# Kernel optimization log

Measured on AMD Instinct MI355X. Metric: run time of the kernel, lower is better.

The kernel has to match this reference:

```python
"""One inference step (DEPTH layers) of a hybrid decoder with parallel gated token mixers.

Per layer (sandwich RMSNorm around every sub-layer, Conformer-style macaron FFNs):
  x = x + 0.5 * RMSNorm_post(SwiGLU_1(RMSNorm_pre(x)))
  h = RMSNorm(x); u = h @ W_in  (single combined projection, columns partitioned as
      [A_b | A_c | A_x | B_x | B_gate | gate_A | gate_B])
      branch A (short gated conv): yA = W_outA( A_b * dwconv3( A_c * A_x ) )
      branch B (Griffin recurrent block): yB = W_outB( gelu(B_gate) * RG-LRU( dwconv4(B_x) ) )
      m = (sigmoid(gate_A) * yA + sigmoid(gate_B) * yB) @ W_o
  x = x + RMSNorm_post(m)
  x = x + 0.5 * RMSNorm_post(SwiGLU_2(RMSNorm_pre(x)))
16 learned meta tokens are prepended to every prompt sequence and dropped from y_prompt.

Inputs:
  x_prompt      (BATCH, SEQ, D_MODEL)
  x_sample      (DEC_BATCH, DEC_SEQ, D_MODEL)
  state_conv_a  (DEPTH, DEC_BATCH, CONV_A_W-1, D_CONV)  last rows of A_c*A_x (conv-A input)
  state_conv_b  (DEPTH, DEC_BATCH, CONV_B_W-1, D_RNN)   last rows of B_x (conv-B input)
  state_rglru   (DEPTH, DEC_BATCH, D_RNN)               RG-LRU hidden state
  meta_tokens   (N_META, D_MODEL), then per-layer weights with leading DEPTH axis.
Output tuple:
  (y_prompt (BATCH, SEQ, D_MODEL),
   y_sample (DEC_BATCH, DEC_SEQ, D_MODEL),
   new_conv_a_prompt (DEPTH, BATCH, CONV_A_W-1, D_CONV),
   new_conv_b_prompt (DEPTH, BATCH, CONV_B_W-1, D_RNN),
   new_rglru_prompt  (DEPTH, BATCH, D_RNN),
   new_conv_a_sample (DEPTH, DEC_BATCH, CONV_A_W-1, D_CONV),
   new_conv_b_sample (DEPTH, DEC_BATCH, CONV_B_W-1, D_RNN),
   new_rglru_sample  (DEPTH, DEC_BATCH, D_RNN))
"""
import jax, jax.numpy as jnp
from jax import lax

D_MODEL = 1024
BATCH = 8
SEQ = 2048
DEPTH = 1
DEC_BATCH = 128
DEC_SEQ = 1

N_META = 16
D_CONV = D_MODEL
CONV_A_W = 3
D_RNN = D_MODEL
N_RNN_HEADS = 16
RNN_HEAD_DIM = D_RNN // N_RNN_HEADS
CONV_B_W = 4
RG_C = 8.0
D_FF = 2816
D_IN = 3 * D_CONV + 2 * D_RNN + 2 * D_MODEL
EPS = 1e-6


def _rmsnorm(x, g):
    xf = x.astype(jnp.float32)
    y = xf * lax.rsqrt(jnp.mean(xf * xf, axis=-1, keepdims=True) + EPS) * g.astype(jnp.float32)
    return y.astype(x.dtype)


def _swiglu(x, w_gate, w_up, w_down):
    return (jax.nn.silu(x @ w_gate) * (x @ w_up)) @ w_down


def _causal_dwconv(x, buf, w):
    T = x.shape[1]
    K = w.shape[0]
    xp = jnp.concatenate([buf.astype(x.dtype), x], axis=1)
    y = xp[:, 0:T] * w[0]
    for k in range(1, K):
        y = y + xp[:, k:k + T] * w[k]
    return y, xp[:, xp.shape[1] - (K - 1):]


def _rglru(x, h0, w_r, b_r, w_i, b_i, lam):
    Bsz, T, _ = x.shape
    xh = x.reshape(Bsz, T, N_RNN_HEADS, RNN_HEAD_DIM)
    r = jax.nn.sigmoid((jnp.einsum('bthi,hij->bthj', xh, w_r).reshape(Bsz, T, D_RNN) + b_r).astype(jnp.float32))
    i = jax.nn.sigmoid((jnp.einsum('bthi,hij->bthj', xh, w_i).reshape(Bsz, T, D_RNN) + b_i).astype(jnp.float32))
    log_a = -RG_C * r * jax.nn.softplus(-lam.astype(jnp.float32))
    a = jnp.exp(log_a)
    u = jnp.sqrt(-jnp.expm1(2.0 * log_a)) * (i * x.astype(jnp.float32))

    def step(h, au):
        a_t, u_t = au
        h = a_t * h + u_t
        return h, h

    h_last, hs = lax.scan(step, h0, (jnp.swapaxes(a, 0, 1), jnp.swapaxes(u, 0, 1)))
    return jnp.swapaxes(hs, 0, 1).astype(x.dtype), h_last


def _mixer(h, buf_a, buf_b, h0, p):
    u = h @ p['w_in']
    idx = [D_CONV, 2 * D_CONV, 3 * D_CONV, 3 * D_CONV + D_RNN,
           3 * D_CONV + 2 * D_RNN, 3 * D_CONV + 2 * D_RNN + D_MODEL]
    a_b, a_c, a_x, b_x, b_gate, g_a, g_b = jnp.split(u, idx, axis=-1)
    conv_a, new_buf_a = _causal_dwconv(a_c * a_x, buf_a, p['conv_a_w'])
    y_a = (a_b * conv_a) @ p['w_out_a']
    conv_b, new_buf_b = _causal_dwconv(b_x, buf_b, p['conv_b_w'])
    conv_b = conv_b + p['conv_b_b']
    rg, h_last = _rglru(conv_b, h0, p['w_rg_r'], p['b_rg_r'], p['w_rg_i'], p['b_rg_i'], p['rg_lambda'])
    y_b = (jax.nn.gelu(b_gate, approximate=True) * rg) @ p['w_out_b']
    merged = jax.nn.sigmoid(g_a) * y_a + jax.nn.sigmoid(g_b) * y_b
    return merged @ p['w_o'], new_buf_a, new_buf_b, h_last


def _layer(x, buf_a, buf_b, h0, p):
    x = x + 0.5 * _rmsnorm(_swiglu(_rmsnorm(x, p['g_ffn1_pre']), p['w_ffn1_gate'], p['w_ffn1_up'], p['w_ffn1_down']), p['g_ffn1_post'])
    m, nba, nbb, hl = _mixer(_rmsnorm(x, p['g_mix_pre']), buf_a, buf_b, h0, p)
    x = x + _rmsnorm(m, p['g_mix_post'])
    x = x + 0.5 * _rmsnorm(_swiglu(_rmsnorm(x, p['g_ffn2_pre']), p['w_ffn2_gate'], p['w_ffn2_up'], p['w_ffn2_down']), p['g_ffn2_post'])
    return x, nba, nbb, hl


def setup_inputs(seed: int = 0) -> dict:
    key = jax.random.key(seed)
    ks = iter(jax.random.split(key, 40))
    f32 = jnp.float32

    def nrm(shape, scale):
        return jax.random.normal(next(ks), shape, f32) * scale

    def gain(shape):
        return 1.0 + 0.05 * jax.random.normal(next(ks), shape, f32)

    L = DEPTH
    ac = jax.random.uniform(next(ks), (L, D_RNN), f32, 0.9, 0.999)
    a0 = ac ** (1.0 / RG_C)
    lam = jnp.log(a0) - jnp.log1p(-a0)
    return {
        'x_prompt': nrm((BATCH, SEQ, D_MODEL), 1.0),
        'x_sample': nrm((DEC_BATCH, DEC_SEQ, D_MODEL), 1.0),
        'state_conv_a': nrm((L, DEC_BATCH, CONV_A_W - 1, D_CONV), 1.0),
        'state_conv_b': nrm((L, DEC_BATCH, CONV_B_W - 1, D_RNN), 1.0),
        'state_rglru': nrm((L, DEC_BATCH, D_RNN), 0.5),
        'meta_tokens': nrm((N_META, D_MODEL), 1.0),
        'g_ffn1_pre': gain((L, D_MODEL)),
        'g_ffn1_post': gain((L, D_MODEL)),
        'w_ffn1_gate': nrm((L, D_MODEL, D_FF), D_MODEL ** -0.5),
        'w_ffn1_up': nrm((L, D_MODEL, D_FF), D_MODEL ** -0.5),
        'w_ffn1_down': nrm((L, D_FF, D_MODEL), D_FF ** -0.5),
        'g_mix_pre': gain((L, D_MODEL)),
        'g_mix_post': gain((L, D_MODEL)),
        'w_in': nrm((L, D_MODEL, D_IN), D_MODEL ** -0.5),
        'conv_a_w': nrm((L, CONV_A_W, D_CONV), CONV_A_W ** -0.5),
        'w_out_a': nrm((L, D_CONV, D_MODEL), D_CONV ** -0.5),
        'conv_b_w': nrm((L, CONV_B_W, D_RNN), CONV_B_W ** -0.5),
        'conv_b_b': nrm((L, D_RNN), 0.02),
        'w_rg_r': nrm((L, N_RNN_HEADS, RNN_HEAD_DIM, RNN_HEAD_DIM), RNN_HEAD_DIM ** -0.5),
        'b_rg_r': nrm((L, D_RNN), 0.02),
        'w_rg_i': nrm((L, N_RNN_HEADS, RNN_HEAD_DIM, RNN_HEAD_DIM), RNN_HEAD_DIM ** -0.5),
        'b_rg_i': nrm((L, D_RNN), 0.02),
        'rg_lambda': lam,
        'w_out_b': nrm((L, D_RNN, D_MODEL), D_RNN ** -0.5),
        'w_o': nrm((L, D_MODEL, D_MODEL), D_MODEL ** -0.5),
        'g_ffn2_pre': gain((L, D_MODEL)),
        'g_ffn2_post': gain((L, D_MODEL)),
        'w_ffn2_gate': nrm((L, D_MODEL, D_FF), D_MODEL ** -0.5),
        'w_ffn2_up': nrm((L, D_MODEL, D_FF), D_MODEL ** -0.5),
        'w_ffn2_down': nrm((L, D_FF, D_MODEL), D_FF ** -0.5),
    }


def reference(x_prompt, x_sample, state_conv_a, state_conv_b, state_rglru, meta_tokens,
              g_ffn1_pre, g_ffn1_post, w_ffn1_gate, w_ffn1_up, w_ffn1_down,
              g_mix_pre, g_mix_post, w_in, conv_a_w, w_out_a, conv_b_w, conv_b_b,
              w_rg_r, b_rg_r, w_rg_i, b_rg_i, rg_lambda, w_out_b, w_o,
              g_ffn2_pre, g_ffn2_post, w_ffn2_gate, w_ffn2_up, w_ffn2_down):
    Bp = x_prompt.shape[0]
    meta = jnp.broadcast_to(meta_tokens.astype(x_prompt.dtype)[None], (Bp, N_META, D_MODEL))
    xp = jnp.concatenate([meta, x_prompt], axis=1)
    xs = x_sample
    pa, pb, ph, sa, sb, sh = [], [], [], [], [], []
    for l in range(DEPTH):
        p = {
            'g_ffn1_pre': g_ffn1_pre[l], 'g_ffn1_post': g_ffn1_post[l],
            'w_ffn1_gate': w_ffn1_gate[l], 'w_ffn1_up': w_ffn1_up[l], 'w_ffn1_down': w_ffn1_down[l],
            'g_mix_pre': g_mix_pre[l], 'g_mix_post': g_mix_post[l], 'w_in': w_in[l],
            'conv_a_w': conv_a_w[l], 'w_out_a': w_out_a[l], 'conv_b_w': conv_b_w[l], 'conv_b_b': conv_b_b[l],
            'w_rg_r': w_rg_r[l], 'b_rg_r': b_rg_r[l], 'w_rg_i': w_rg_i[l], 'b_rg_i': b_rg_i[l],
            'rg_lambda': rg_lambda[l], 'w_out_b': w_out_b[l], 'w_o': w_o[l],
            'g_ffn2_pre': g_ffn2_pre[l], 'g_ffn2_post': g_ffn2_post[l],
            'w_ffn2_gate': w_ffn2_gate[l], 'w_ffn2_up': w_ffn2_up[l], 'w_ffn2_down': w_ffn2_down[l],
        }
        za = jnp.zeros((Bp, CONV_A_W - 1, D_CONV), xp.dtype)
        zb = jnp.zeros((Bp, CONV_B_W - 1, D_RNN), xp.dtype)
        zh = jnp.zeros((Bp, D_RNN), jnp.float32)
        xp, nba, nbb, nh = _layer(xp, za, zb, zh, p)
        pa.append(nba.astype(state_conv_a.dtype))
        pb.append(nbb.astype(state_conv_b.dtype))
        ph.append(nh.astype(state_rglru.dtype))
        xs, nba, nbb, nh = _layer(xs, state_conv_a[l], state_conv_b[l], state_rglru[l].astype(jnp.float32), p)
        sa.append(nba.astype(state_conv_a.dtype))
        sb.append(nbb.astype(state_conv_b.dtype))
        sh.append(nh.astype(state_rglru.dtype))
    y_prompt = xp[:, N_META:]
    y_sample = xs
    return (y_prompt, y_sample, jnp.stack(pa), jnp.stack(pb), jnp.stack(ph), jnp.stack(sa), jnp.stack(sb), jnp.stack(sh))
```

## Files before the change

kernel.hip:

```cpp
#include <hip/hip_runtime.h>
#include <hip/hip_cooperative_groups.h>
#include <cstdio>
namespace cg = cooperative_groups;

#ifndef REP_MASK
#define REP_MASK 0
#endif
#ifndef SINGLE_LAUNCH
#define SINGLE_LAUNCH 1
#endif

#define LAS __attribute__((address_space(3)))
typedef unsigned short bf16_t;
typedef short bf16x8 __attribute__((ext_vector_type(8)));
typedef float f32x4 __attribute__((ext_vector_type(4)));
typedef unsigned u32x4 __attribute__((ext_vector_type(4)));
typedef unsigned u32x2 __attribute__((ext_vector_type(2)));

constexpr int D = 1024, DFF = 2816, DIN = 7168;
constexpr int NB = 8, SEQ = 2048, NMETA = 16, TP = SEQ + NMETA;
constexpr int MP = NB * TP;
constexpr int NS = 128;
constexpr int M = MP + NS;
constexpr int CHUNK = 48, NCH = TP / CHUNK;
// ... 137 lines not shown
            PG8_STAGE(PG8_SB(0, 1), b2 + hstep, voffB);
            PG8_WAIT_V(6); PG8_BAR; PG8_MMA(1, 1, At, B1); PG8_BAR;
            PG8_LDB(B0, 1, 0); PG8_SCHED; PG8_LDA(At, 1, 0); PG8_STAGE(PG8_SA(0, 1), a2 + hstep, voffA);
            PG8_WAIT_L(8); PG8_BAR; PG8_WAIT_L(0); PG8_MMA(0, 0, At, B0); PG8_BAR; PG8_SCHED;
            PG8_LDB(B1, 1, 1); PG8_STAGE(PG8_SB(1, 0), b3, voffB);
            PG8_BAR; PG8_WAIT_L(0); PG8_MMA(0, 1, At, B1); PG8_BAR;
            PG8_LDA(At, 1, 1); PG8_STAGE(PG8_SA(1, 0), a3, voffA);
            PG8_BAR; PG8_WAIT_L(0); PG8_MMA(1, 0, At, B0); PG8_BAR; PG8_SCHED;
            PG8_STAGE(PG8_SB(1, 1), b3 + hstep, voffB);
            PG8_WAIT_V(6); PG8_BAR; PG8_MMA(1, 1, At, B1); PG8_BAR;
        }
        E(acc, cur, wr, wc, fr, fq);
        if (!has_next) break;
#pragma unroll
        for (int a = 0; a < 2; ++a)
#pragma unroll
            for (int b = 0; b < 2; ++b)
#pragma unroll
                for (int m = 0; m < 4; ++m)
#pragma unroll
                    for (int n = 0; n < 2; ++n) acc[a][b][m][n] = (f32x4){0.f, 0.f, 0.f, 0.f};
        cur = nxt; cA = nA; cB = nB; nt = cur.nk; ++ui;
    }
    PG8_WAIT_V(0);
    if (wr == 0) PG8_BAR;
    PG8_BAR;
#undef PG8_SA
#undef PG8_SB
#undef PG8_STAGE
#undef PG8_LDA
#undef PG8_LDB
#undef PG8_MMA
#undef PG8_WAIT_V
#undef PG8_WAIT_L
#undef PG8_BAR
#undef PG8_SCHED
}

struct EpiBF {
    static constexpr bool PERM = true;
    bf16_t* O; size_t zO; float* P; int nz;
    __device__ __forceinline__ void operator()(const f32x4 (&acc)[2][2][4][2], const Unit& u, int wr, int wc, int fr, int fq) const {
        const int col0 = u.pn * BM + wc * 32 + 8 * fq;
        if (u.part < 0) {
            const int row0 = u.pm * BM + wr * 64 + fr; bf16_t* base = O + (size_t)u.z * zO;
#pragma unroll
            for (int ai = 0; ai < 2; ++ai)
#pragma unroll
                for (int m = 0; m < 4; ++m) { bf16_t* rowp = base + (size_t)(row0 + ai * HALF + m * 16) * D + col0;
#pragma unroll
                    for (int bj = 0; bj < 2; ++bj) { const f32x4 v0 = acc[ai][bj][m][0], v1 = acc[ai][bj][m][1];
                        u32x4 w; w.x = cvt_pk_bf16(v0[0], v0[1]); w.y = cvt_pk_bf16(v0[2], v0[3]); w.z = cvt_pk_bf16(v1[0], v1[1]); w.w = cvt_pk_bf16(v1[2], v1[3]);
                        *(u32x4*)(rowp + bj * HALF) = w; } }
        } else {
            const int row0 = wr * 64 + fr; float* base = P + (size_t)(u.part * nz + u.z) * (BM * D);
#pragma unroll
            for (int ai = 0; ai < 2; ++ai)
#pragma unroll
                for (int m = 0; m < 4; ++m) { float* rowp = base + (size_t)(row0 + ai * HALF + m * 16) * D + col0;
#pragma unroll
                    for (int bj = 0; bj < 2; ++bj) { *(f32x4*)(rowp + bj * HALF) = acc[ai][bj][m][0]; *(f32x4*)(rowp + bj * HALF + 4) = acc[ai][bj][m][1]; } }
        }
    }
};
struct EpiGU {
    static constexpr bool PERM = true;
    bf16_t* O; bool dry;
    __device__ __forceinline__ void operator()(const f32x4 (&acc)[2][2][4][2], const Unit& u, int wr, int wc, int fr, int fq) const {
        if (dry) return;
        const int row0 = u.pm * BM + wr * 64 + fr, col0 = u.pn * HALF + wc * 32 + 8 * fq;
#pragma unroll
        for (int ai = 0; ai < 2; ++ai)
#pragma unroll
            for (int m = 0; m < 4; ++m) { bf16_t* rowp = O + (size_t)(row0 + ai * HALF + m * 16) * DFF + col0;
                float v[8];
#pragma unroll
                for (int n = 0; n < 2; ++n)
#pragma unroll
                    for (int j = 0; j < 4; ++j) { const float gt = acc[ai][0][m][n][j], up = acc[ai][1][m][n][j]; v[n * 4 + j] = gt * sigm(gt) * up; }
                u32x4 w; w.x = cvt_pk_bf16(v[0], v[1]); w.y = cvt_pk_bf16(v[2], v[3]); w.z = cvt_pk_bf16(v[4], v[5]); w.w = cvt_pk_bf16(v[6], v[7]);
                *(u32x4*)rowp = w; }
    }
};
struct EpiIN {
    static constexpr bool PERM = true;
    bf16_t* U;
    __device__ __forceinline__ void operator()(const f32x4 (&acc)[2][2][4][2], const Unit& u, int wr, int wc, int fr, int fq) const {
        const int row0 = u.pm * BM + wr * 64 + fr;
        if (u.pn >= 4 && u.pn < 12) {
            const int col0 = (u.pn - 4) * HALF + wc * 32 + 8 * fq; bf16_t* base = U + 2 * SLOT;
#pragma unroll
            for (int ai = 0; ai < 2; ++ai)
#pragma unroll
                for (int m = 0; m < 4; ++m) { bf16_t* rowp = base + (size_t)(row0 + ai * HALF + m * 16) * D + col0;
                    const f32x4 v0 = acc[ai][0][m][0] * acc[ai][1][m][0], v1 = acc[ai][0][m][1] * acc[ai][1][m][1];
                    u32x4 w; w.x = cvt_pk_bf16(v0[0], v0[1]); w.y = cvt_pk_bf16(v0[2], v0[3]); w.z = cvt_pk_bf16(v1[0], v1[1]); w.w = cvt_pk_bf16(v1[2], v1[3]);
                    *(u32x4*)rowp = w; }
        } else {
            int slot, ct; if (u.pn < 4) { slot = 0; ct = u.pn; } else { const int sg = (u.pn - 12) >> 2; slot = sg == 0 ? 3 : (sg == 1 ? 1 : sg + 2); ct = (u.pn - 12) & 3; }
            const int col0 = ct * BM + wc * 32 + 8 * fq; bf16_t* base = U + (size_t)slot * SLOT;
#pragma unroll
            for (int ai = 0; ai < 2; ++ai)
#pragma unroll
                for (int m = 0; m < 4; ++m) { bf16_t* rowp = base + (size_t)(row0 + ai * HALF + m * 16) * D + col0;
#pragma unroll
                    for (int bj = 0; bj < 2; ++bj) { const f32x4 v0 = acc[ai][bj][m][0], v1 = acc[ai][bj][m][1];
                        u32x4 w; w.x = cvt_pk_bf16(v0[0], v0[1]); w.y = cvt_pk_bf16(v0[2], v0[3]); w.z = cvt_pk_bf16(v1[0], v1[1]); w.w = cvt_pk_bf16(v1[2], v1[3]);
                        *(u32x4*)(rowp + bj * HALF) = w; } }
        }
    }
};
}

__device__ __forceinline__ int conv_map(int mode, int n) {
    if (mode == 0) return n;
    if (mode == 1) return 256 * (n >> 7) + (n & 127);
    if (mode == 2) return 256 * (n >> 7) + 128 + (n & 127);
    const int seg = n >> 10, j = n & 1023;
    if (seg == 0) return j;
    if (seg == 1) return 1024 + 256 * (j >> 7) + (j & 127);
    if (seg == 2) return 1024 + 256 * (j >> 7) + 128 + (j & 127);
    return 3072 + (seg - 3) * 1024 + j;
}
struct ConvE { const float* src; bf16_t* dst; const float* gk; int K, N, mode, t; };
__device__ __forceinline__ bool conv_decode(const Params& p, int set, int T, ConvE& e) {
    if (set < 2) {
        const int a = set ? 27 : 8; const float* gk = p.in[set ? 25 : 6];
        if (T < 704)       { e.src = p.in[a];     e.dst = (bf16_t*)(p.ws + WS_WGU); e.gk = gk;      e.K = 1024; e.N = 2816; e.mode = 1; e.t = T; }
        else if (T < 1408) { e.src = p.in[a + 1]; e.dst = (bf16_t*)(p.ws + WS_WGU); e.gk = gk;      e.K = 1024; e.N = 2816; e.mode = 2; e.t = T - 704; }
        else if (T < 2112) { e.src = p.in[a + 2]; e.dst = (bf16_t*)(p.ws + WS_WD);  e.gk = nullptr; e.K = 2816; e.N = 1024; e.mode = 0; e.t = T - 1408; }
        else return false;
    } else {
        if (T < 1792)      { e.src = p.in[13]; e.dst = (bf16_t*)(p.ws + WS_WIN); e.gk = p.in[11]; e.K = 1024; e.N = 7168; e.mode = 3; e.t = T; }
        else if (T < 2048) { e.src = p.in[15]; e.dst = (bf16_t*)(p.ws + WS_WOAB); e.gk = nullptr; e.K = 1024; e.N = 1024; e.mode = 0; e.t = T - 1792; }
        else if (T < 2304) { e.src = p.in[23]; e.dst = (bf16_t*)(p.ws + WS_WOAB + (size_t)1024 * 1024 * 2); e.gk = nullptr; e.K = 1024; e.N = 1024; e.mode = 0; e.t = T - 2048; }
        else if (T < 2560) { e.src = p.in[24]; e.dst = (bf16_t*)(p.ws + WS_WO);  e.gk = nullptr;  e.K = 1024; e.N = 1024; e.mode = 0; e.t = T - 2304; }
        else return false;
    }
    return true;
}
__device__ __forceinline__ void conv_load(const ConvE& e, int tid, f32x4& v0, f32x4& v1) {
    const int ntn = e.N >> 6; const int tk = e.t / ntn, tn = e.t - tk * ntn;
    const float* s0 = e.src + (size_t)(tk * 64 + (tid >> 4)) * e.N + tn * 64 + (tid & 15) * 4;
    v0 = *(const f32x4*)s0; v1 = *(const f32x4*)(s0 + (size_t)32 * e.N);
}
__device__ __forceinline__ void conv_emit(const ConvE& e, int tid, const f32x4& v0, const f32x4& v1, LAS float* sl) {
    const int ntn = e.N >> 6; const int tk = e.t / ntn, tn = e.t - tk * ntn; const int k0 = tk * 64, n0 = tn * 64;
    { LAS float* d = sl + (tid >> 4) * 65 + (tid & 15) * 4; d[0] = v0[0]; d[1] = v0[1]; d[2] = v0[2]; d[3] = v0[3]; d += 32 * 65; d[0] = v1[0]; d[1] = v1[1]; d[2] = v1[2]; d[3] = v1[3]; }
    __syncthreads();
    const int n = tid >> 3, ko = (tid & 7) * 8;
    float f[8];
#pragma unroll
    for (int i = 0; i < 8; ++i) f[i] = sl[(ko + i) * 65 + n];
    if (e.gk) {
        const f32x4 g0 = *(const f32x4*)(e.gk + k0 + ko), g1 = *(const f32x4*)(e.gk + k0 + ko + 4);
#pragma unroll
        for (int i = 0; i < 4; ++i) { f[i] *= g0[i]; f[4 + i] *= g1[i]; }
    }
    u32x4 w; w.x = cvt_pk_bf16(f[0], f[1]); w.y = cvt_pk_bf16(f[2], f[3]); w.z = cvt_pk_bf16(f[4], f[5]); w.w = cvt_pk_bf16(f[6], f[7]);
    *(u32x4*)(e.dst + (size_t)conv_map(e.mode, n0 + n) * e.K + k0 + ko) = w;
    __syncthreads();
}
__device__ __forceinline__ void convert_set(const Params& p, int set, LAS unsigned char* lds, int tid) {
    ConvE e, en; f32x4 v0, v1, n0 = {0.f, 0.f, 0.f, 0.f}, n1 = {0.f, 0.f, 0.f, 0.f};
    int T = blockIdx.x;
    bool have = conv_decode(p, set, T, e);
    if (have) conv_load(e, tid, v0, v1);
    while (have) {
        T += gridDim.x;
        const bool hn = conv_decode(p, set, T, en);
        if (hn) conv_load(en, tid, n0, n1);
        conv_emit(e, tid, v0, v1, (LAS float*)lds);
        e = en; v0 = n0; v1 = n1; have = hn;
    }
}

__device__ __forceinline__ void norm_phase(const Params& p, int mode, int tid, bool dry, int nsplit) {
    const int lane = tid & 63, gw = blockIdx.x * 8 + (tid >> 6), nw = gridDim.x * 8;
    const float* gpost = mode == 1 ? p.in[7] : (mode == 2 ? p.in[12] : p.in[26]);
    const float cc = mode == 2 ? 1.0f : 0.5f;
    const bf16_t* Yb = (const bf16_t*)(p.ws + WS_Y); const float* PY = (const float*)(p.ws + WS_PY); bf16_t* H = (bf16_t*)(p.ws + WS_H); float* SC = (float*)(p.ws + WS_SC);
    for (int r = gw; r < M; r += nw) {
        f32x4 xv[4];
        if (mode == 0) {
            const float* xin = x0row(p, r);
#pragma unroll
            for (int q = 0; q < 4; ++q) xv[q] = *(const f32x4*)(xin + lane * 4 + 256 * q);
        } else {
            const float sc = SC[r];
#pragma unroll
            for (int q = 0; q < 4; ++q) { const u32x2 w = *(const u32x2*)(H + (size_t)r * D + lane * 4 + 256 * q); xv[q] = (f32x4){bflo(w.x), bfhi(w.x), bflo(w.y), bfhi(w.y)} * sc; }
            f32x4 yv[4]; float ss = 0.f;
            if (r < MAINR) {
#pragma unroll
                for (int q = 0; q < 4; ++q) { const u32x2 w = *(const u32x2*)(Yb + (size_t)r * D + lane * 4 + 256 * q); yv[q] = (f32x4){bflo(w.x), bfhi(w.x), bflo(w.y), bfhi(w.y)}; }
            } else {
#pragma unroll
                for (int q = 0; q < 4; ++q) yv[q] = (f32x4){0.f, 0.f, 0.f, 0.f};
                for (int ks = 0; ks < nsplit; ++ks) {
#pragma unroll
                    for (int q = 0; q < 4; ++q) yv[q] += *(const f32x4*)(PY + ((size_t)ks * 256 + (r - MAINR)) * D + lane * 4 + 256 * q);
                }
            }
#pragma unroll
            for (int q = 0; q < 4; ++q) ss += yv[q][0] * yv[q][0] + yv[q][1] * yv[q][1] + yv[q][2] * yv[q][2] + yv[q][3] * yv[q][3];
            ss = wave_sum(ss, lane);
            const float rs = cc * rsqrtf(ss * (1.0f / D) + EPS);
#pragma unroll
            for (int q = 0; q < 4; ++q) xv[q] += yv[q] * rs * *(const f32x4*)(gpost + lane * 4 + 256 * q);
        }
        if (mode == 3) {
            float* xo;
            if (r >= MP) xo = p.out + O_YS + (size_t)(r - MP) * D;
            else { const int b = r / TP, t = r - b * TP; if (t < NMETA) continue; xo = p.out + O_YP + ((size_t)b * SEQ + (t - NMETA)) * D; }
#pragma unroll
            for (int q = 0; q < 4; ++q) *(f32x4*)(xo + lane * 4 + 256 * q) = xv[q];
        } else {
            float ss = 0.f;
#pragma unroll
            for (int q = 0; q < 4; ++q) ss += xv[q][0] * xv[q][0] + xv[q][1] * xv[q][1] + xv[q][2] * xv[q][2] + xv[q][3] * xv[q][3];
            ss = wave_sum(ss, lane);
            const float ms = ss * (1.0f / D) + EPS; const float rs = rsqrtf(ms);
            if (!dry) {
#pragma unroll
                for (int q = 0; q < 4; ++q) { const f32x4 hv = xv[q] * rs; u32x2 w; w.x = cvt_pk_bf16(hv[0], hv[1]); w.y = cvt_pk_bf16(hv[2], hv[3]);
                    *(u32x2*)(H + (size_t)r * D + lane * 4 + 256 * q) = w; }
                if (lane == 0) SC[r] = ms * rs;
            }
        }
    }
}

constexpr int WL_BYTES = 11264;
__device__ __forceinline__ void scan_item(const Params& p, int b, int j, int h, LAS unsigned char* wl, const LAS unsigned char* wlds, int lane, bool dry) {
    bf16_t* U = (bf16_t*)(p.ws + WS_U);
    const bf16_t* bx = U + 3 * SLOT; bf16_t* bg = U + 1 * SLOT; bf16_t* pp = (bf16_t*)p.out;
    float* summ = (float*)(p.ws + WS_SUMM);
    const int c = h * 64 + lane, fr = lane & 15, fq = lane >> 4;
    const size_t row0 = (size_t)b * TP + (size_t)j * CHUNK;
    const bf16_t* bx0 = bx + row0 * D; bf16_t* bg0 = bg + row0 * D; bf16_t* pp0 = pp + row0 * D;
    const LAS unsigned char* wq = wlds + fr * 144 + fq * 16;
    float brv[4], biv[4], lcv[4];
#pragma unroll
    for (int nt = 0; nt < 4; ++nt) { const int ch = h * 64 + nt * 16 + fr; brv[nt] = p.in[19][ch]; biv[nt] = p.in[21][ch]; lcv[nt] = -8.0f * log1pf(expf(-p.in[22][ch])); }
    const float w0 = p.in[16][c], w1 = p.in[16][D + c], w2 = p.in[16][2 * D + c], w3 = p.in[16][3 * D + c], cbias = p.in[17][c];
    float xm3 = 0.f, xm2 = 0.f, xm1 = 0.f;
    if (j > 0) { xm3 = bf2f(bx0[-3 * D + c]); xm2 = bf2f(bx0[-2 * D + c]); xm1 = bf2f(bx0[-1 * D + c]); }
    float hh = 0.f, ap = 1.f;
    LAS unsigned short* cbT = (LAS unsigned short*)wl;
    LAS float* xu = (LAS float*)(wl + 2304);
    LAS float* aS = (LAS float*)(wl + 2304 + 4352);
    bf16_t xr[16], gr[16], xn[16];
#pragma unroll
    for (int tt = 0; tt < 16; ++tt) xr[tt] = bx0[tt * D + c];
#pragma unroll
    for (int g = 0; g < 3; ++g) {
        const int r0 = g * 16;
#pragma unroll
        for (int tt = 0; tt < 16; ++tt) gr[tt] = bg0[(r0 + tt) * D + c];
        if (g < 2) {
#pragma unroll
            for (int tt = 0; tt < 16; ++tt) xn[tt] = bx0[(r0 + 16 + tt) * D + c];
        }
#pragma unroll
        for (int tt = 0; tt < 16; ++tt) { const float x = bf2f(xr[tt]); const float cb = w0 * xm3 + w1 * xm2 + w2 * xm1 + w3 * x + cbias; xm3 = xm2; xm2 = xm1; xm1 = x;
            cbT[tt * 72 + lane] = f2bf(cb); xu[tt * 68 + lane] = cb; }
        __builtin_amdgcn_wave_barrier();
        const bf16x8 a0 = *(const LAS bf16x8*)(cbT + fr * 72 + fq * 8), a1 = *(const LAS bf16x8*)(cbT + fr * 72 + 32 + fq * 8);
        f32x4 accR[4], accI[4];
#pragma unroll
        for (int nt = 0; nt < 4; ++nt) {
            const bf16x8 r0w = *(const LAS bf16x8*)(wq + nt * 2304), r1w = *(const LAS bf16x8*)(wq + nt * 2304 + 64);
            const bf16x8 i0w = *(const LAS bf16x8*)(wq + 9216 + nt * 2304), i1w = *(const LAS bf16x8*)(wq + 9216 + nt * 2304 + 64);
            accR[nt] = __builtin_amdgcn_mfma_f32_16x16x32_bf16(a0, r0w, (f32x4){0.f, 0.f, 0.f, 0.f}, 0, 0, 0);
            accR[nt] = __builtin_amdgcn_mfma_f32_16x16x32_bf16(a1, r1w, accR[nt], 0, 0, 0);
            accI[nt] = __builtin_amdgcn_mfma_f32_16x16x32_bf16(a0, i0w, (f32x4){0.f, 0.f, 0.f, 0.f}, 0, 0, 0);
            accI[nt] = __builtin_amdgcn_mfma_f32_16x16x32_bf16(a1, i1w, accI[nt], 0, 0, 0);
        }
#pragma unroll
        for (int nt = 0; nt < 4; ++nt)
#pragma unroll
            for (int i = 0; i < 4; ++i) { const int idx = (fq * 4 + i) * 68 + nt * 16 + fr; const float x = xu[idx];
                const float r = sigm(accR[nt][i] + brv[nt]), ig = sigm(accI[nt][i] + biv[nt]);
                const float la = lcv[nt] * r; const float a = __expf(la);
                const float z2 = 2.0f * la;
                const float m2s = -z2 * (1.0f + z2 * (0.5f + z2 * (0.16666667f + z2 * (0.041666668f + z2 * (0.0083333338f + z2 * 0.0013888889f)))));
                const float m2 = z2 > -0.25f ? m2s : 1.0f - a * a;
                xu[idx] = __builtin_amdgcn_sqrtf(m2) * ig * x; aS[idx] = a; }
        __builtin_amdgcn_wave_barrier();
#pragma unroll
        for (int tt = 0; tt < 16; ++tt) { const float a = aS[tt * 68 + lane], uu = xu[tt * 68 + lane]; hh = a * hh + uu; ap *= a;
            const float gl = gelu_tanh(bf2f(gr[tt]));
            if (!dry) bg0[(r0 + tt) * D + c] = f2bf(gl * hh);
            pp0[(r0 + tt) * D + c] = f2bf(gl * ap); }
        __builtin_amdgcn_wave_barrier();
        if (g < 2) {
#pragma unroll
            for (int tt = 0; tt < 16; ++tt) xr[tt] = xn[tt];
        }
    }
    *(float2*)(summ + (((size_t)b * NCH + j) * D + c) * 2) = make_float2(ap, hh);
    if (j == NCH - 1) { p.out[O_CBP + ((size_t)b * 3 + 0) * D + c] = xm3; p.out[O_CBP + ((size_t)b * 3 + 1) * D + c] = xm2; p.out[O_CBP + ((size_t)b * 3 + 2) * D + c] = xm1; }
}
__device__ __forceinline__ void scan_phase(const Params& p, LAS unsigned char* lds, int tid, bool dry) {
    const int wid = __builtin_amdgcn_readfirstlane(tid >> 6), lane = tid & 63;
    LAS unsigned char* wl = lds + wid * WL_BYTES;
    LAS unsigned char* wlds = lds + 8 * WL_BYTES;
    const int h = blockIdx.x & 15;
    {
        const bf16_t* wt = (const bf16_t*)(p.ws + WS_WRG);
#pragma unroll
        for (int q = 0; q < 2; ++q) { const int e = tid + q * 512, g = e >> 9, jrow = (e >> 3) & 63, pc = e & 7;
            *(LAS u32x4*)(wlds + g * 9216 + jrow * 144 + pc * 16) = *(const u32x4*)(wt + (size_t)g * 65536 + (size_t)(h * 64 + jrow) * 64 + pc * 8); }
    }
    __syncthreads();
    const int nbh = gridDim.x >> 4;
    for (int it = (blockIdx.x >> 4) * 8 + wid; it < NB * NCH; it += nbh * 8) scan_item(p, it / NCH, it % NCH, h, wl, wlds, lane, dry);
    __syncthreads();
}
__device__ __forceinline__ void fix_phase(const Params& p, LAS unsigned char* lds, int tid, bool dry) {
    bf16_t* zb = (bf16_t*)(p.ws + WS_U) + 1 * SLOT; const bf16_t* pp = (const bf16_t*)p.out;
    const float* summ = (const float*)(p.ws + WS_SUMM);
    LAS float* cs = (LAS float*)lds;
    for (int it = blockIdx.x; it < NB * (NCH - 1); it += gridDim.x) {
        const int b = it / (NCH - 1), j = it % (NCH - 1) + 1;
#pragma unroll
        for (int cq = 0; cq < 2; ++cq) {
            const int c = tid + cq * 512; const float* sp = summ + ((size_t)b * NCH * D + c) * 2; float hh = 0.f;
            for (int i0 = 0; i0 < j; i0 += 16) {
                float va[16], vh[16];
#pragma unroll
                for (int k = 0; k < 16; ++k) { if (i0 + k < j) { const float2 v = *(const float2*)(sp + (size_t)(i0 + k) * D * 2); va[k] = v.x; vh[k] = v.y; } else { va[k] = 1.f; vh[k] = 0.f; } }
#pragma unroll
                for (int k = 0; k < 16; ++k) hh = va[k] * hh + vh[k];
            }
            cs[c] = hh;
            if (j == NCH - 1) { const float2 v = *(const float2*)(sp + (size_t)j * D * 2); p.out[O_RGP + (size_t)b * D + c] = v.x * hh + v.y; }
        }
        __syncthreads();
        const size_t row0 = (size_t)b * TP + (size_t)j * CHUNK;
#pragma unroll 4
        for (int q = 0; q < CHUNK * 128 / 512; ++q) {
            const int e = tid + q * 512, tt = e >> 7, vc = e & 127; const size_t o = (row0 + tt) * D + vc * 8;
            const u32x4 zq = *(const u32x4*)(zb + o), pq = *(const u32x4*)(pp + o);
            const f32x4 c0 = *(const LAS f32x4*)(cs + vc * 8), c1 = *(const LAS f32x4*)(cs + vc * 8 + 4);
            u32x4 w;
            w.x = cvt_pk_bf16(bflo(zq.x) + bflo(pq.x) * c0[0], bfhi(zq.x) + bfhi(pq.x) * c0[1]); w.y = cvt_pk_bf16(bflo(zq.y) + bflo(pq.y) * c0[2], bfhi(zq.y) + bfhi(pq.y) * c0[3]);
            w.z = cvt_pk_bf16(bflo(zq.z) + bflo(pq.z) * c1[0], bfhi(zq.z) + bfhi(pq.z) * c1[1]); w.w = cvt_pk_bf16(bflo(zq.w) + bflo(pq.w) * c1[2], bfhi(zq.w) + bfhi(pq.w) * c1[3]);
            if (!dry) *(u32x4*)(zb + o) = w;
        }
        __syncthreads();
    }
}
__device__ __forceinline__ void za_phase(const Params& p, int tid, bool dry) {
    bf16_t* U = (bf16_t*)(p.ws + WS_U); bf16_t* ab = U; const bf16_t* ca = U + 2 * SLOT;
    const float* cw = p.in[14];
    for (int idx = blockIdx.x * 512 + tid; idx < NB * 129 * 128; idx += gridDim.x * 512) {
        const int vc = idx & 127, tb = (idx >> 7) % 129, b = idx / (128 * 129); const int c0 = vc * 8;
        float w[3][8];
#pragma unroll
        for (int k = 0; k < 3; ++k) { const f32x4 a = *(const f32x4*)(cw + k * D + c0), bq = *(const f32x4*)(cw + k * D + c0 + 4);
#pragma unroll
            for (int e = 0; e < 4; ++e) { w[k][e] = a[e]; w[k][4 + e] = bq[e]; } }
        const size_t r0 = (size_t)b * TP + (size_t)tb * 16;
        float p2[8], p1[8];
        if (tb > 0) { const u32x4 q2 = *(const u32x4*)(ca + (r0 - 2) * D + c0), q1 = *(const u32x4*)(ca + (r0 - 1) * D + c0);
#pragma unroll
            for (int e = 0; e < 4; ++e) { p2[2 * e] = bflo(q2[e]); p2[2 * e + 1] = bfhi(q2[e]); p1[2 * e] = bflo(q1[e]); p1[2 * e + 1] = bfhi(q1[e]); } }
        else {
#pragma unroll
            for (int e = 0; e < 8; ++e) { p2[e] = 0.f; p1[e] = 0.f; } }
#pragma unroll 4
        for (int tt = 0; tt < 16; ++tt) {
            const u32x4 qc = *(const u32x4*)(ca + (r0 + tt) * D + c0), qa = *(const u32x4*)(ab + (r0 + tt) * D + c0);
            float cv[8], av[8], zv[8];
#pragma unroll
            for (int e = 0; e < 4; ++e) { cv[2 * e] = bflo(qc[e]); cv[2 * e + 1] = bfhi(qc[e]); av[2 * e] = bflo(qa[e]); av[2 * e + 1] = bfhi(qa[e]); }
#pragma unroll
            for (int e = 0; e < 8; ++e) { zv[e] = av[e] * (w[0][e] * p2[e] + w[1][e] * p1[e] + w[2][e] * cv[e]); p2[e] = p1[e]; p1[e] = cv[e]; }
            u32x4 o; o.x = cvt_pk_bf16(zv[0], zv[1]); o.y = cvt_pk_bf16(zv[2], zv[3]); o.z = cvt_pk_bf16(zv[4], zv[5]); o.w = cvt_pk_bf16(zv[6], zv[7]);
            if (!dry) *(u32x4*)(ab + (r0 + tt) * D + c0) = o;
        }
        if (tb == 128) {
            float* o2 = p.out + O_CAP + ((size_t)b * 2 + 0) * D + c0; float* o1 = p.out + O_CAP + ((size_t)b * 2 + 1) * D + c0;
            *(f32x4*)o2 = (f32x4){p2[0], p2[1], p2[2], p2[3]}; *(f32x4*)(o2 + 4) = (f32x4){p2[4], p2[5], p2[6], p2[7]};
            *(f32x4*)o1 = (f32x4){p1[0], p1[1], p1[2], p1[3]}; *(f32x4*)(o1 + 4) = (f32x4){p1[4], p1[5], p1[6], p1[7]};
        }
    }
}
__device__ __forceinline__ void sample_phase(const Params& p, LAS unsigned char* lds, int tid) {
    bf16_t* U = (bf16_t*)(p.ws + WS_U);
    LAS float* cbs = (LAS float*)lds;
    for (int s = (int)blockIdx.x - 128; s >= 0 && s < NS; s += 128) {
#pragma unroll
        for (int cq = 0; cq < 2; ++cq) {
            const int c = tid + cq * 512; const size_t ro = (size_t)(MP + s) * D + c;
            const float cav = bf2f(U[2 * SLOT + ro]), abv = bf2f(U[ro]);
            const float s0 = p.in[2][((size_t)s * 2 + 0) * D + c], s1 = p.in[2][((size_t)s * 2 + 1) * D + c];
            const float cva = p.in[14][c] * s0 + p.in[14][D + c] * s1 + p.in[14][2 * D + c] * cav;
            U[ro] = f2bf(abv * cva);
            p.out[O_CAS + ((size_t)s * 2 + 0) * D + c] = s1; p.out[O_CAS + ((size_t)s * 2 + 1) * D + c] = cav;
            const float bxv = bf2f(U[3 * SLOT + ro]);
            const float t0 = p.in[3][((size_t)s * 3 + 0) * D + c], t1 = p.in[3][((size_t)s * 3 + 1) * D + c], t2 = p.in[3][((size_t)s * 3 + 2) * D + c];
            const float cb = p.in[16][c] * t0 + p.in[16][D + c] * t1 + p.in[16][2 * D + c] * t2 + p.in[16][3 * D + c] * bxv + p.in[17][c];
            p.out[O_CBS + ((size_t)s * 3 + 0) * D + c] = t1; p.out[O_CBS + ((size_t)s * 3 + 1) * D + c] = t2; p.out[O_CBS + ((size_t)s * 3 + 2) * D + c] = bxv;
            cbs[c] = cb;
        }
        __syncthreads();
        {
            const int h = tid >> 6, jj = tid & 63;
            float ar0 = 0.f, ai0 = 0.f, ar1 = 0.f, ai1 = 0.f;
            const float* wr_ = p.in[18] + (size_t)h * 4096 + jj; const float* wi_ = p.in[20] + (size_t)h * 4096 + jj;
#pragma unroll 16
            for (int i = 0; i < 64; ++i) { const float x0 = cbs[h * 64 + i], x1 = cbs[512 + h * 64 + i];
                ar0 += x0 * wr_[i * 64]; ai0 += x0 * wi_[i * 64]; ar1 += x1 * wr_[8 * 4096 + i * 64]; ai1 += x1 * wi_[8 * 4096 + i * 64]; }
#pragma unroll
            for (int cq = 0; cq < 2; ++cq) {
                const int c = tid + cq * 512; const size_t ro = (size_t)(MP + s) * D + c;
                const float lc = -8.0f * log1pf(expf(-p.in[22][c]));
                const float r = sigm((cq ? ar1 : ar0) + p.in[19][c]), ig = sigm((cq ? ai1 : ai0) + p.in[21][c]); const float la = lc * r; const float a = expf(la); const float mult = sqrtf(-expm1f(2.0f * la));
                const float hn = a * p.in[4][(size_t)s * D + c] + mult * ig * cbs[c];
                p.out[O_RGS + (size_t)s * D + c] = hn;
                U[1 * SLOT + ro] = f2bf(gelu_tanh(bf2f(U[1 * SLOT + ro])) * hn);
            }
        }
        __syncthreads();
    }
}

__device__ __forceinline__ void merge_phase(const Params& p, int tid) {
    const bf16_t* U = (const bf16_t*)(p.ws + WS_U); bf16_t* H = (bf16_t*)p.out; const float* PO = (const float*)(p.ws + WS_POAB);
    for (size_t i = (size_t)blockIdx.x * 512 + tid; i < SLOT / 8; i += (size_t)gridDim.x * 512) {
        const u32x4 ga = *(const u32x4*)(U + 4 * SLOT + i * 8), gb = *(const u32x4*)(U + 5 * SLOT + i * 8);
        float ya[8], yb[8];
        const int row = (int)(i >> 7);
        if (row < MAINR) {
            const u32x4 a = *(const u32x4*)(U + 2 * SLOT + i * 8), b = *(const u32x4*)(U + 3 * SLOT + i * 8);
#pragma unroll
            for (int e = 0; e < 4; ++e) { ya[2 * e] = bflo(a[e]); ya[2 * e + 1] = bfhi(a[e]); yb[2 * e] = bflo(b[e]); yb[2 * e + 1] = bfhi(b[e]); }
        } else {
            const size_t o = (size_t)(row - MAINR) * D + (size_t)(i & 127) * 8;
#pragma unroll
            for (int e = 0; e < 8; ++e) { ya[e] = 0.f; yb[e] = 0.f; }
#pragma unroll
            for (int ks = 0; ks < 4; ++ks) {
                const f32x4 a0 = *(const f32x4*)(PO + (size_t)(ks * 2 + 0) * (256 * D) + o), a1 = *(const f32x4*)(PO + (size_t)(ks * 2 + 0) * (256 * D) + o + 4);
                const f32x4 b0 = *(const f32x4*)(PO + (size_t)(ks * 2 + 1) * (256 * D) + o), b1 = *(const f32x4*)(PO + (size_t)(ks * 2 + 1) * (256 * D) + o + 4);
#pragma unroll
                for (int e = 0; e < 4; ++e) { ya[e] += a0[e]; ya[4 + e] += a1[e]; yb[e] += b0[e]; yb[4 + e] += b1[e]; }
            }
        }
        u32x4 o4;
#pragma unroll
        for (int e = 0; e < 4; ++e) { const float lo = sigm(bflo(ga[e])) * ya[2 * e] + sigm(bflo(gb[e])) * yb[2 * e], hi = sigm(bfhi(ga[e])) * ya[2 * e + 1] + sigm(bfhi(gb[e])) * yb[2 * e + 1]; o4[e] = cvt_pk_bf16(lo, hi); }
        *(u32x4*)(H + i * 8) = o4;
    }
}

#define XB_TMO      128
#define XB_XCNT(j)  (256  + 64 * (j))
#define XB_XSUB(j)  (1280 + 64 * (j))
#define XB_XGEN(j)  (2304 + 64 * (j))
#define XB_TOP      3328
#define XB_TOPGEN   3392
#define XCD_BAR_WORDS 3456
#define XB_SPIN_CAP (1u << 18)
__device__ __forceinline__ unsigned xb_ld(unsigned* p)              { return __hip_atomic_load(p, __ATOMIC_RELAXED, __HIP_MEMORY_SCOPE_AGENT); }
__device__ __forceinline__ unsigned xb_add(unsigned* p, unsigned v) { return __hip_atomic_fetch_add(p, v, __ATOMIC_RELAXED, __HIP_MEMORY_SCOPE_AGENT); }
__device__ __forceinline__ unsigned xb_xcc_id() { return (unsigned)__builtin_amdgcn_s_getreg((3 << 11) | 20) & 0xFu; }
#define XB_SPIN(cond, bar) do { unsigned _sp = 0; while (cond) { __builtin_amdgcn_s_sleep(1); \
    if ((++_sp & 255u) == 0u) { if (xb_ld(&(bar)[XB_TMO])) break; if (_sp > XB_SPIN_CAP) { atomicAdd(&(bar)[XB_TMO], 1u); break; } } } } while (0)
struct XcdBarrier { unsigned* bar; unsigned x; volatile LAS unsigned* st; };
__device__ __forceinline__ XcdBarrier xcd_barrier_post(unsigned* bar, volatile LAS unsigned* st) {
    XcdBarrier b; b.bar = bar; b.x = xb_xcc_id(); b.st = st;
    if (threadIdx.x == 0) (void)xb_add(&bar[XB_XCNT(b.x)], 1u);
    return b;
}
__device__ __forceinline__ void xcd_barrier_complete(unsigned* bar, unsigned x, unsigned& nloc, unsigned& nx) {
    const unsigned G = gridDim.x * gridDim.y * gridDim.z;
    unsigned sum, cnt, mine, sp = 0u;
    for (;;) {
        sum = 0u; cnt = 0u; mine = 0u;
#pragma unroll
        for (unsigned j = 0; j < 16; ++j) { const unsigned c = xb_ld(&bar[XB_XCNT(j)]); sum += c; cnt += (c > 0u) ? 1u : 0u; mine = (j == x) ? c : mine; }
        if (sum == G) break;
        __builtin_amdgcn_s_sleep(1);
        if ((++sp & 255u) == 0u) { if (xb_ld(&bar[XB_TMO])) break; if (sp > XB_SPIN_CAP) { atomicAdd(&bar[XB_TMO], 1u); break; } }
    }
    nloc = mine > 0u ? mine : 1u; nx = cnt > 0u ? cnt : 1u;
}
__device__ __forceinline__ void xcd_barrier(const XcdBarrier& b) {
    asm volatile("s_waitcnt vmcnt(0)" ::: "memory");
    __syncthreads();
    if (threadIdx.x == 0) {
        unsigned* bar = b.bar;
        __builtin_amdgcn_s_waitcnt(0);
        unsigned nloc = b.st[0], nx = b.st[1];
        if (nloc == 0u) { xcd_barrier_complete(bar, b.x, nloc, nx); b.st[0] = nloc; b.st[1] = nx; }
        const unsigned old = xb_add(&bar[XB_XSUB(b.x)], 1u);
        const unsigned gen = old / nloc;
        if (old + 1u == (gen + 1u) * nloc) {
            __builtin_amdgcn_fence(__ATOMIC_RELEASE, "agent");
            asm volatile("s_waitcnt vmcnt(0)" ::: "memory");
            const unsigned og = xb_add(&bar[XB_TOP], 1u);
            const unsigned tg = og / nx;
            if (og + 1u == (tg + 1u) * nx) xb_add(&bar[XB_TOPGEN], 1u);
            else XB_SPIN(xb_ld(&bar[XB_TOPGEN]) == tg, bar);
            __builtin_amdgcn_fence(__ATOMIC_ACQUIRE, "agent");
            xb_add(&bar[XB_XGEN(b.x)], 1u);
            asm volatile("s_waitcnt vmcnt(0)" ::: "memory");
        } else {
            XB_SPIN(xb_ld(&bar[XB_XGEN(b.x)]) == gen, bar);
            __builtin_amdgcn_fence(__ATOMIC_ACQUIRE, "agent");
            asm volatile("s_waitcnt vmcnt(0)" ::: "memory");
        }
    }
    __syncthreads();
}

constexpr int NPHASE = 14;
constexpr int LDS_BYTES = 131072 + 16;
__global__ void __launch_bounds__(512, 2) mk_fwd(Params p, int ph_lo, int ph_hi) {
    extern __shared__ __attribute__((aligned(16))) unsigned char shm[];
    LAS unsigned char* lds = (LAS unsigned char*)shm;
    cg::grid_group grid = cg::this_grid();
    if (threadIdx.x == 0) { *(LAS u32x4*)(lds + 131072) = (u32x4){0u, 0u, 0u, 0u}; }
    __syncthreads();
    const XcdBarrier xb = xcd_barrier_post((unsigned*)(p.ws + WS_BAR), (volatile LAS unsigned*)(lds + 131072));
    for (int ph2 = ph_lo * 2; ph2 < ph_hi * 2; ++ph2) {
        const int ph = ph2 >> 1; const bool dry = !(ph2 & 1);
        if (dry && !((REP_MASK >> ph) & 1)) continue;
        int tid = threadIdx.x; asm volatile("" : "+v"(tid));
        if (ph == 0) {
            convert_set(p, 0, lds, tid);
            bf16_t* wt = (bf16_t*)(p.ws + WS_WRG);
            for (int o = blockIdx.x * 512 + tid; o < 2 * 65536; o += gridDim.x * 512) { const int g = o >> 16, h = (o >> 12) & 15, j = (o >> 6) & 63, i = o & 63;
                wt[o] = f2bf((g ? p.in[20] : p.in[18])[(size_t)(h * 64 + i) * 64 + j]); }
            norm_phase(p, 0, tid, dry, 0);
        } else if (ph == 1 || ph == 11) {
            pg8::Gemm g{(const bf16_t*)(p.ws + WS_H), (const bf16_t*)(p.ws + WS_WGU), M, 2 * DFF, D, 0, 0};
            pg8::StaticOrder S; S.init(M, 2 * DFF, D, gridDim.x, blockIdx.x);
            pg8::EpiGU E{(bf16_t*)(p.ws + WS_ACT), dry};
            pg8::gemm_phase(lds, g, S, E);
        } else if (ph == 2 || ph == 12 || ph == 9 || ph == 7) {
            const bool dn = (ph == 2 || ph == 12), oab = (ph == 7);
            pg8::Gemm g{dn ? (const bf16_t*)(p.ws + WS_ACT) : (oab ? (const bf16_t*)(p.ws + WS_U) : (const bf16_t*)p.out), (const bf16_t*)(p.ws + (dn ? WS_WD : (oab ? WS_WOAB : WS_WO))), M, D, dn ? DFF : D, SB, (size_t)1024 * 1024 * 2};
            pg8::SplitOrder S; S.init(oab ? 2 * D : D, dn ? DFF : D, gridDim.x, blockIdx.x, dn ? 11 : 4, 4);
            pg8::EpiBF E{(bf16_t*)(p.ws + (oab ? WS_U + 2 * SB : WS_Y)), SLOT, (float*)(p.ws + (oab ? WS_POAB : WS_PY)), oab ? 2 : 1};
            pg8::gemm_phase(lds, g, S, E);
            if (!dry && ph == 2) convert_set(p, 2, lds, tid);
            if (!dry && ph == 9) convert_set(p, 1, lds, tid);
        } else if (ph == 3) {
            norm_phase(p, 1, tid, dry, 11);
        } else if (ph == 4) {
            pg8::Gemm g{(const bf16_t*)(p.ws + WS_H), (const bf16_t*)(p.ws + WS_WIN), M, DIN, D, 0, 0};
            pg8::StaticOrder S; S.init(M, DIN, D, gridDim.x, blockIdx.x);
            pg8::EpiIN E{(bf16_t*)(p.ws + WS_U)};
            pg8::gemm_phase(lds, g, S, E);
        } else if (ph == 5) {
            scan_phase(p, lds, tid, dry);
        } else if (ph == 6) {
            if (!dry) sample_phase(p, lds, tid);
            fix_phase(p, lds, tid, dry);
            za_phase(p, tid, dry);
        } else if (ph == 8) {
            merge_phase(p, tid);
        } else if (ph == 10) {
            norm_phase(p, 2, tid, dry, 4);
        } else if (ph == 13) {
            norm_phase(p, 3, tid, dry, 11);
        }
        if (ph2 + 1 < ph_hi * 2) { if (ph_hi > NPHASE) grid.sync(); else xcd_barrier(xb); }
    }
}

extern "C" void kernel_launch(void* const* d_in, const int* in_sizes, int n_in, void* d_out, int out_size, void* d_ws, size_t ws_size, hipStream_t stream) {
    if (n_in != 30 || ws_size < WS_END) { fprintf(stderr, "kernel_launch: unexpected n_in %d / ws_size %zu (need %zu)\n", n_in, ws_size, (size_t)WS_END); return; }
    Params p{};
    for (int i = 0; i < 30; ++i) p.in[i] = (const float*)d_in[i];
    p.out = (float*)d_out; p.ws = (unsigned char*)d_ws;
    (void)hipFuncSetAttribute((const void*)mk_fwd, hipFuncAttributeMaxDynamicSharedMemorySize, LDS_BYTES);
    static int grid_blocks = 0;
    if (!grid_blocks) {
        int dev = 0, cus = 0, per_cu = 0;
        (void)hipGetDevice(&dev);
        (void)hipDeviceGetAttribute(&cus, hipDeviceAttributeMultiprocessorCount, dev);
        (void)hipOccupancyMaxActiveBlocksPerMultiprocessor(&per_cu, (const void*)mk_fwd, 512, LDS_BYTES);
        if (per_cu < 1) { fprintf(stderr, "kernel_launch: occupancy query says %d blocks/CU\n", per_cu); per_cu = 1; }
        grid_blocks = cus;
    }
    (void)hipMemsetAsync((unsigned char*)d_ws + WS_BAR, 0, 16384, stream);
#if SINGLE_LAUNCH
    int lo = 0, hi = NPHASE;
    void* args[] = {&p, &lo, &hi};
    hipError_t e = hipLaunchCooperativeKernel((const void*)mk_fwd, dim3(grid_blocks), dim3(512), args, LDS_BYTES, stream);
    if (e != hipSuccess) fprintf(stderr, "cooperative launch failed: %s (grid %d)\n", hipGetErrorString(e), grid_blocks);
#else
    for (int ph = 0; ph < NPHASE; ++ph) hipLaunchKernelGGL(mk_fwd, dim3(grid_blocks), dim3(512), LDS_BYTES, stream, p, ph, ph + 1);
#endif
}
```

Baseline: 1.312 ms.

## Move sample RG-LRU step into scan phase using MFMA, vectorize conv-A sample

```diff
diff --git a/kernel.hip b/kernel.hip
--- a/kernel.hip
+++ b/kernel.hip
@@ -463,6 +463,58 @@
     *(float2*)(summ + (((size_t)b * NCH + j) * D + c) * 2) = make_float2(ap, hh);
     if (j == NCH - 1) { p.out[O_CBP + ((size_t)b * 3 + 0) * D + c] = xm3; p.out[O_CBP + ((size_t)b * 3 + 1) * D + c] = xm2; p.out[O_CBP + ((size_t)b * 3 + 2) * D + c] = xm1; }
 }
+__device__ __forceinline__ void sample_item(const Params& p, int k, int h, LAS unsigned char* wl, const LAS unsigned char* wlds, int lane) {
+    bf16_t* U = (bf16_t*)(p.ws + WS_U);
+    const int c = h * 64 + lane, fr = lane & 15, fq = lane >> 4;
+    const size_t row0 = (size_t)MP + (size_t)k * 16; const int s0 = k * 16;
+    const bf16_t* bx0 = U + 3 * SLOT + row0 * D; bf16_t* bg0 = U + 1 * SLOT + row0 * D;
+    const LAS unsigned char* wq = wlds + fr * 144 + fq * 16;
+    float brv[4], biv[4], lcv[4];
+#pragma unroll
+    for (int nt = 0; nt < 4; ++nt) { const int ch = h * 64 + nt * 16 + fr; brv[nt] = p.in[19][ch]; biv[nt] = p.in[21][ch]; lcv[nt] = -8.0f * log1pf(expf(-p.in[22][ch])); }
+    const float w0 = p.in[16][c], w1 = p.in[16][D + c], w2 = p.in[16][2 * D + c], w3 = p.in[16][3 * D + c], cbias = p.in[17][c];
+    LAS unsigned short* cbT = (LAS unsigned short*)wl;
+    LAS float* xu = (LAS float*)(wl + 2304);
+    LAS float* aS = (LAS float*)(wl + 2304 + 4352);
+    const float* sb = p.in[3] + (size_t)s0 * 3 * D + c;
+#pragma unroll
+    for (int tt = 0; tt < 16; ++tt) {
+        const float x = bf2f(bx0[tt * D + c]); const float t0 = sb[(tt * 3 + 0) * D], t1 = sb[(tt * 3 + 1) * D], t2 = sb[(tt * 3 + 2) * D];
+        const float cb = w0 * t0 + w1 * t1 + w2 * t2 + w3 * x + cbias;
+        float* ob = p.out + O_CBS + ((size_t)(s0 + tt) * 3) * D + c; ob[0] = t1; ob[D] = t2; ob[2 * D] = x;
+        cbT[tt * 72 + lane] = f2bf(cb); xu[tt * 68 + lane] = cb;
+    }
+    __builtin_amdgcn_wave_barrier();
+    const bf16x8 a0 = *(const LAS bf16x8*)(cbT + fr * 72 + fq * 8), a1 = *(const LAS bf16x8*)(cbT + fr * 72 + 32 + fq * 8);
+    f32x4 accR[4], accI[4];
+#pragma unroll
+    for (int nt = 0; nt < 4; ++nt) {
+        const bf16x8 r0w = *(const LAS bf16x8*)(wq + nt * 2304), r1w = *(const LAS bf16x8*)(wq + nt * 2304 + 64);
+        const bf16x8 i0w = *(const LAS bf16x8*)(wq + 9216 + nt * 2304), i1w = *(const LAS bf16x8*)(wq + 9216 + nt * 2304 + 64);
+        accR[nt] = __builtin_amdgcn_mfma_f32_16x16x32_bf16(a0, r0w, (f32x4){0.f, 0.f, 0.f, 0.f}, 0, 0, 0);
+        accR[nt] = __builtin_amdgcn_mfma_f32_16x16x32_bf16(a1, r1w, accR[nt], 0, 0, 0);
+        accI[nt] = __builtin_amdgcn_mfma_f32_16x16x32_bf16(a0, i0w, (f32x4){0.f, 0.f, 0.f, 0.f}, 0, 0, 0);
+        accI[nt] = __builtin_amdgcn_mfma_f32_16x16x32_bf16(a1, i1w, accI[nt], 0, 0, 0);
+    }
+#pragma unroll
+    for (int nt = 0; nt < 4; ++nt)
+#pragma unroll
+        for (int i = 0; i < 4; ++i) { const int idx = (fq * 4 + i) * 68 + nt * 16 + fr; const float x = xu[idx];
+            const float r = sigm(accR[nt][i] + brv[nt]), ig = sigm(accI[nt][i] + biv[nt]);
+            const float la = lcv[nt] * r; const float a = __expf(la);
+            const float z2 = 2.0f * la;
+            const float m2s = -z2 * (1.0f + z2 * (0.5f + z2 * (0.16666667f + z2 * (0.041666668f + z2 * (0.0083333338f + z2 * 0.0013888889f)))));
+            const float m2 = z2 > -0.25f ? m2s : 1.0f - a * a;
+            xu[idx] = __builtin_amdgcn_sqrtf(m2) * ig * x; aS[idx] = a; }
+    __builtin_amdgcn_wave_barrier();
+#pragma unroll
+    for (int tt = 0; tt < 16; ++tt) {
+        const float hn = aS[tt * 68 + lane] * p.in[4][(size_t)(s0 + tt) * D + c] + xu[tt * 68 + lane];
+        p.out[O_RGS + (size_t)(s0 + tt) * D + c] = hn;
+        bg0[tt * D + c] = f2bf(gelu_tanh(bf2f(bg0[tt * D + c])) * hn);
+    }
+    __builtin_amdgcn_wave_barrier();
+}
 __device__ __forceinline__ void scan_phase(const Params& p, LAS unsigned char* lds, int tid, bool dry) {
     const int wid = __builtin_amdgcn_readfirstlane(tid >> 6), lane = tid & 63;
     LAS unsigned char* wl = lds + wid * WL_BYTES;
@@ -477,6 +529,9 @@
     __syncthreads();
     const int nbh = gridDim.x >> 4;
     for (int it = (blockIdx.x >> 4) * 8 + wid; it < NB * NCH; it += nbh * 8) scan_item(p, it / NCH, it % NCH, h, wl, wlds, lane, dry);
+    if (!dry && (int)(blockIdx.x >> 4) == nbh - 1) {
+        for (int k = wid; k < NS / 16; k += 8) sample_item(p, k, h, wl, wlds, lane);
+    }
     __syncthreads();
 }
 __device__ __forceinline__ void fix_phase(const Params& p, LAS unsigned char* lds, int tid, bool dry) {
@@ -548,44 +603,26 @@
             *(f32x4*)o1 = (f32x4){p1[0], p1[1], p1[2], p1[3]}; *(f32x4*)(o1 + 4) = (f32x4){p1[4], p1[5], p1[6], p1[7]};
         }
     }
-}
-__device__ __forceinline__ void sample_phase(const Params& p, LAS unsigned char* lds, int tid) {
-    bf16_t* U = (bf16_t*)(p.ws + WS_U);
-    LAS float* cbs = (LAS float*)lds;
-    for (int s = (int)blockIdx.x - 128; s >= 0 && s < NS; s += 128) {
-#pragma unroll
-        for (int cq = 0; cq < 2; ++cq) {
-            const int c = tid + cq * 512; const size_t ro = (size_t)(MP + s) * D + c;
-            const float cav = bf2f(U[2 * SLOT + ro]), abv = bf2f(U[ro]);
-            const float s0 = p.in[2][((size_t)s * 2 + 0) * D + c], s1 = p.in[2][((size_t)s * 2 + 1) * D + c];
-            const float cva = p.in[14][c] * s0 + p.in[14][D + c] * s1 + p.in[14][2 * D + c] * cav;
-            U[ro] = f2bf(abv * cva);
-            p.out[O_CAS + ((size_t)s * 2 + 0) * D + c] = s1; p.out[O_CAS + ((size_t)s * 2 + 1) * D + c] = cav;
-            const float bxv = bf2f(U[3 * SLOT + ro]);
-            const float t0 = p.in[3][((size_t)s * 3 + 0) * D + c], t1 = p.in[3][((size_t)s * 3 + 1) * D + c], t2 = p.in[3][((size_t)s * 3 + 2) * D + c];
-            const float cb = p.in[16][c] * t0 + p.in[16][D + c] * t1 + p.in[16][2 * D + c] * t2 + p.in[16][3 * D + c] * bxv + p.in[17][c];
-            p.out[O_CBS + ((size_t)s * 3 + 0) * D + c] = t1; p.out[O_CBS + ((size_t)s * 3 + 1) * D + c] = t2; p.out[O_CBS + ((size_t)s * 3 + 2) * D + c] = bxv;
-            cbs[c] = cb;
-        }
-        __syncthreads();
-        {
-            const int h = tid >> 6, jj = tid & 63;
-            float ar0 = 0.f, ai0 = 0.f, ar1 = 0.f, ai1 = 0.f;
-            const float* wr_ = p.in[18] + (size_t)h * 4096 + jj; const float* wi_ = p.in[20] + (size_t)h * 4096 + jj;
-#pragma unroll 16
-            for (int i = 0; i < 64; ++i) { const float x0 = cbs[h * 64 + i], x1 = cbs[512 + h * 64 + i];
-                ar0 += x0 * wr_[i * 64]; ai0 += x0 * wi_[i * 64]; ar1 += x1 * wr_[8 * 4096 + i * 64]; ai1 += x1 * wi_[8 * 4096 + i * 64]; }
-#pragma unroll
-            for (int cq = 0; cq < 2; ++cq) {
-                const int c = tid + cq * 512; const size_t ro = (size_t)(MP + s) * D + c;
-                const float lc = -8.0f * log1pf(expf(-p.in[22][c]));
-                const float r = sigm((cq ? ar1 : ar0) + p.in[19][c]), ig = sigm((cq ? ai1 : ai0) + p.in[21][c]); const float la = lc * r; const float a = expf(la); const float mult = sqrtf(-expm1f(2.0f * la));
-                const float hn = a * p.in[4][(size_t)s * D + c] + mult * ig * cbs[c];
-                p.out[O_RGS + (size_t)s * D + c] = hn;
-                U[1 * SLOT + ro] = f2bf(gelu_tanh(bf2f(U[1 * SLOT + ro])) * hn);
-            }
-        }
-        __syncthreads();
+    if (!dry) {
+        for (int idx = blockIdx.x * 512 + tid; idx < NS * 128; idx += gridDim.x * 512) {
+            const int vc = idx & 127, sm = idx >> 7, c0 = vc * 8; const size_t ro = (size_t)(MP + sm) * D + c0;
+            const u32x4 qc = *(const u32x4*)(ca + ro), qa = *(const u32x4*)(ab + ro);
+            const float* sa = p.in[2] + (size_t)sm * 2 * D + c0;
+            float h0[8], h1[8], cv[8], zv[8];
+            { const f32x4 a0 = *(const f32x4*)sa, a1 = *(const f32x4*)(sa + 4), b0 = *(const f32x4*)(sa + D), b1 = *(const f32x4*)(sa + D + 4);
+#pragma unroll
+              for (int e = 0; e < 4; ++e) { h0[e] = a0[e]; h0[4 + e] = a1[e]; h1[e] = b0[e]; h1[4 + e] = b1[e]; } }
+#pragma unroll
+            for (int e = 0; e < 4; ++e) { cv[2 * e] = bflo(qc[e]); cv[2 * e + 1] = bfhi(qc[e]); }
+#pragma unroll
+            for (int e = 0; e < 8; ++e) { const float wa0 = cw[c0 + e], wa1 = cw[D + c0 + e], wa2 = cw[2 * D + c0 + e];
+                const float av = (e & 1) ? bfhi(qa[e >> 1]) : bflo(qa[e >> 1]); zv[e] = av * (wa0 * h0[e] + wa1 * h1[e] + wa2 * cv[e]); }
+            u32x4 o; o.x = cvt_pk_bf16(zv[0], zv[1]); o.y = cvt_pk_bf16(zv[2], zv[3]); o.z = cvt_pk_bf16(zv[4], zv[5]); o.w = cvt_pk_bf16(zv[6], zv[7]);
+            *(u32x4*)(ab + ro) = o;
+            float* o0 = p.out + O_CAS + ((size_t)sm * 2 + 0) * D + c0; float* o1 = o0 + D;
+            *(f32x4*)o0 = (f32x4){h1[0], h1[1], h1[2], h1[3]}; *(f32x4*)(o0 + 4) = (f32x4){h1[4], h1[5], h1[6], h1[7]};
+            *(f32x4*)o1 = (f32x4){cv[0], cv[1], cv[2], cv[3]}; *(f32x4*)(o1 + 4) = (f32x4){cv[4], cv[5], cv[6], cv[7]};
+        }
     }
 }
 
@@ -721,7 +758,6 @@
         } else if (ph == 5) {
             scan_phase(p, lds, tid, dry);
         } else if (ph == 6) {
-            if (!dry) sample_phase(p, lds, tid);
             fix_phase(p, lds, tid, dry);
             za_phase(p, tid, dry);
         } else if (ph == 8) {
```

After: 1.286 ms. 1.02x faster.
